# Kernel tuning notes

Hardware: AMD Instinct MI355X
Metric: run time of the kernel (lower is better)

## Reference

```python
import math
import jax, jax.numpy as jnp
from jax import lax
import numpy as np

D_MODEL = 1024
BATCH = 16
SEQ = 256
DEPTH = 2
DEC_BATCH = 2
DEC_SEQ = 4096
PAST_LEN = 256

GRID_W = 64
Q_BLOCK = 128
HEAD_DIM = 64
ROPE_THETA = 10000.0
A_HEADS = 4
A_KV_HEADS = 2
A_GROUP = A_HEADS // A_KV_HEADS
A_WIDTH = A_HEADS * HEAD_DIM
B_HEADS = 4
B_QK_DIM = 64
B_V_DIM = 2 * B_QK_DIM
B_WIDTH = B_HEADS * B_V_DIM
C_GROUPS = 4
C_GROUP_DIM = 64
C_WIDTH = C_GROUPS * C_GROUP_DIM
MIX_WIDTH = A_WIDTH + B_WIDTH + C_WIDTH
IN_SIZES = [A_HEADS * HEAD_DIM, A_KV_HEADS * HEAD_DIM, A_KV_HEADS * HEAD_DIM,
            B_HEADS * 2 * B_QK_DIM, B_HEADS * 2 * B_QK_DIM, B_HEADS * B_V_DIM, C_WIDTH]
IN_WIDTH = sum(IN_SIZES)
IN_SPLITS = [int(s) for s in np.cumsum(IN_SIZES)[:-1]]
FFN_DIM = 2816
N_MOD = 9
ALPHA = (2.0 * DEPTH) ** 0.25
BETA = (8.0 * DEPTH) ** -0.25
LN_EPS = 1e-5
RMS_EPS = 1e-6


def layer_norm(x, g, b):
    xf = x.astype(jnp.float32)
    mu = jnp.mean(xf, -1, keepdims=True)
    xc = xf - mu
    var = jnp.mean(xc * xc, -1, keepdims=True)
    return (xc * lax.rsqrt(var + LN_EPS) * g + b).astype(x.dtype)


def rms_norm(x, g):
    xf = x.astype(jnp.float32)
    y = xf * lax.rsqrt(jnp.mean(xf * xf, -1, keepdims=True) + RMS_EPS)
    return (y * g).astype(x.dtype)


def rope_tables(length):
    rows = length // GRID_W
    row = jnp.repeat(jnp.arange(rows), GRID_W).astype(jnp.float32)
    col = jnp.tile(jnp.arange(GRID_W), rows).astype(jnp.float32)
    half = HEAD_DIM // 2
    inv = 1.0 / (ROPE_THETA ** (jnp.arange(0, half, 2, dtype=jnp.float32) / half))
    ar = row[:, None] * inv
    ac = col[:, None] * inv
    cos = jnp.concatenate([jnp.cos(ar), jnp.cos(ar), jnp.cos(ac), jnp.cos(ac)], -1)
    sin = jnp.concatenate([jnp.sin(ar), jnp.sin(ar), jnp.sin(ac), jnp.sin(ac)], -1)
    return cos, sin


def _rot_half(y):
    q = y.shape[-1] // 2
    return jnp.concatenate([-y[..., q:], y[..., :q]], -1)


def apply_rope(x, cos, sin):
    half = HEAD_DIM // 2
    rot = jnp.concatenate([_rot_half(x[..., :half]), _rot_half(x[..., half:])], -1)
    out = x.astype(jnp.float32) * cos[:, None, :] + rot.astype(jnp.float32) * sin[:, None, :]
    return out.astype(x.dtype)


def sweep_queries(fn, q):
    b, length = q.shape[0], q.shape[1]
    nb = length // Q_BLOCK
    qb = jnp.moveaxis(q.reshape((b, nb, Q_BLOCK) + q.shape[2:]), 1, 0)
    out = jnp.moveaxis(lax.map(fn, qb), 0, 1)
    return out.reshape((b, length) + out.shape[3:])


def gqa_attention(q, k, v):
    scale = HEAD_DIM ** -0.5
    def blk(qb):
        s = jnp.einsum('bqhgd,bkhd->bhgqk', qb, k).astype(jnp.float32) * scale
        p = jax.nn.softmax(s, axis=-1)
        return jnp.einsum('bhgqk,bkhd->bqhgd', p.astype(v.dtype), v)
    return sweep_queries(blk, q)


def diff_attention(q, k, v, lam):
    scale = B_QK_DIM ** -0.5
    def blk(qb):
        s = jnp.einsum('bqhcd,bkhcd->bhcqk', qb, k).astype(jnp.float32) * scale
        p = jax.nn.softmax(s, axis=-1)
        w = p[:, :, 0] - lam * p[:, :, 1]
        return jnp.einsum('bhqk,bkhe->bqhe', w.astype(v.dtype), v)
    return sweep_queries(blk, q)


def fourier_mix(u):
    b, length, _ = u.shape
    ug = u.reshape(b, length, C_GROUPS, C_GROUP_DIM).astype(jnp.float32)
    f = jnp.fft.fft2(ug, axes=(1, 3), norm='ortho').real
    return f.reshape(b, length, C_WIDTH).astype(u.dtype)


def token_mix(h, w_in, g_qa, g_ka, lam, lam_init, g_subln, w_fourier, w_out, ctx):
    b, length, _ = h.shape
    proj = h @ w_in
    qa, ka, va, qb, kb, vb, uc = jnp.split(proj, IN_SPLITS, axis=-1)
    qa = rms_norm(qa.reshape(b, length, A_HEADS, HEAD_DIM), g_qa)
    ka = rms_norm(ka.reshape(b, length, A_KV_HEADS, HEAD_DIM), g_ka)
    va = va.reshape(b, length, A_KV_HEADS, HEAD_DIM)
    qb = qb.reshape(b, length, B_HEADS * 2, B_QK_DIM)
    kb = kb.reshape(b, length, B_HEADS * 2, B_QK_DIM)
    vb = vb.reshape(b, length, B_HEADS, B_V_DIM)
    if ctx is None:
        new = (ka, va, kb.reshape(b, length, B_HEADS, 2 * B_QK_DIM), vb)
        ka_all, va_all = ka, va
        kb_all = kb.reshape(b, length, B_HEADS, 2, B_QK_DIM)
        vb_all = vb
    else:
        cos, sin = rope_tables(length)
        qa = apply_rope(qa, cos, sin)
        ka = apply_rope(ka, cos, sin)
        qb = apply_rope(qb, cos, sin)
        kb = apply_rope(kb, cos, sin)
        c_ka, c_va, c_kb, c_vb = ctx
        lc = c_ka.shape[1]
        ka_all = jnp.concatenate([c_ka, ka], 1)
        va_all = jnp.concatenate([c_va, va], 1)
        kb_all = jnp.concatenate([c_kb.reshape(b, lc, B_HEADS, 2, B_QK_DIM),
                                  kb.reshape(b, length, B_HEADS, 2, B_QK_DIM)], 1)
        vb_all = jnp.concatenate([c_vb, vb], 1)
        new = None
    o_a = gqa_attention(qa.reshape(b, length, A_KV_HEADS, A_GROUP, HEAD_DIM), ka_all, va_all)
    o_a = o_a.reshape(b, length, A_WIDTH)
    o_b = diff_attention(qb.reshape(b, length, B_HEADS, 2, B_QK_DIM), kb_all, vb_all, lam)
    o_b = (rms_norm(o_b, g_subln) * (1.0 - lam_init)).reshape(b, length, B_WIDTH)
    o_c = fourier_mix(uc) @ w_fourier
    out = jnp.concatenate([o_a, o_b, o_c], -1) @ w_out
    return out, new


def swiglu(h, w_gu, w_down):
    g, u = jnp.split(h @ w_gu, 2, axis=-1)
    return (jax.nn.silu(g) * u) @ w_down


def trunk(x, cvec, caches, w_mod, b_mod, w_in, g_qa, g_ka, lam_q1, lam_k1, lam_q2, lam_k2,
          g_subln, w_fourier, w_out, w_ffn1_gu, w_ffn1_down, w_ffn2_gu, w_ffn2_down, ln_g, ln_b):
    new_list = []
    for l in range(DEPTH):
        mod = jax.nn.silu(cvec) @ w_mod[l] + b_mod[l]
        sh1, sc1, gt1, sh2, sc2, gt2, sh3, sc3, gt3 = [m[:, None, :] for m in jnp.split(mod, N_MOD, -1)]
        lam_init = 0.8 - 0.6 * math.exp(-0.3 * l)
        lam = (jnp.exp(jnp.sum(lam_q1[l].astype(jnp.float32) * lam_k1[l].astype(jnp.float32)))
               - jnp.exp(jnp.sum(lam_q2[l].astype(jnp.float32) * lam_k2[l].astype(jnp.float32)))
               + lam_init)
        f1 = swiglu(x * (1 + sc1) + sh1, w_ffn1_gu[l], w_ffn1_down[l])
        x = layer_norm(ALPHA * x + 0.5 * gt1 * f1, ln_g[l, 0], ln_b[l, 0])
        ctx = None if caches is None else tuple(cch[:, l] for cch in caches)
        mo, new = token_mix(x * (1 + sc2) + sh2, w_in[l], g_qa[l], g_ka[l], lam, lam_init,
                            g_subln[l], w_fourier[l], w_out[l], ctx)
        x = layer_norm(ALPHA * x + gt2 * mo, ln_g[l, 1], ln_b[l, 1])
        f2 = swiglu(x * (1 + sc3) + sh3, w_ffn2_gu[l], w_ffn2_down[l])
        x = layer_norm(ALPHA * x + 0.5 * gt3 * f2, ln_g[l, 2], ln_b[l, 2])
        if new is not None:
            new_list.append(new)
    return x, new_list


def setup_inputs(seed: int = 0) -> dict:
    key = jax.random.key(seed)
    ks = jax.random.split(key, 32)
    f32 = jnp.float32
    nrm = lambda k, s: jax.random.normal(k, s, f32)
    d = D_MODEL
    return {
        "x_prompt": nrm(ks[0], (BATCH, SEQ, d)),
        "x_sample": nrm(ks[1], (DEC_BATCH, DEC_SEQ, d)),
        "cache_a_k": nrm(ks[2], (DEC_BATCH, DEPTH, PAST_LEN, A_KV_HEADS, HEAD_DIM)),
        "cache_a_v": nrm(ks[3], (DEC_BATCH, DEPTH, PAST_LEN, A_KV_HEADS, HEAD_DIM)),
        "cache_b_k": nrm(ks[4], (DEC_BATCH, DEPTH, PAST_LEN, B_HEADS, 2 * B_QK_DIM)),
        "cache_b_v": nrm(ks[5], (DEC_BATCH, DEPTH, PAST_LEN, B_HEADS, B_V_DIM)),
        "c": nrm(ks[6], (DEC_BATCH, d)),
        "c_ctx": nrm(ks[7], (d,)),
        "w_mod": nrm(ks[8], (DEPTH, d, N_MOD * d)) * (0.5 * d ** -0.5),
        "b_mod": nrm(ks[9], (DEPTH, N_MOD * d)) * 0.01,
        "w_in": nrm(ks[10], (DEPTH, d, IN_WIDTH)) * d ** -0.5,
        "g_qa": 1.0 + 0.02 * nrm(ks[11], (DEPTH, HEAD_DIM)),
        "g_ka": 1.0 + 0.02 * nrm(ks[12], (DEPTH, HEAD_DIM)),
        "lam_q1": 0.1 * nrm(ks[13], (DEPTH, B_QK_DIM)),
        "lam_k1": 0.1 * nrm(ks[14], (DEPTH, B_QK_DIM)),
        "lam_q2": 0.1 * nrm(ks[15], (DEPTH, B_QK_DIM)),
        "lam_k2": 0.1 * nrm(ks[16], (DEPTH, B_QK_DIM)),
        "g_subln": 1.0 + 0.02 * nrm(ks[17], (DEPTH, B_V_DIM)),
        "w_fourier": nrm(ks[18], (DEPTH, C_WIDTH, C_WIDTH)) * C_WIDTH ** -0.5,
        "w_out": nrm(ks[19], (DEPTH, MIX_WIDTH, d)) * (BETA * MIX_WIDTH ** -0.5),
        "w_ffn1_gu": nrm(ks[20], (DEPTH, d, 2 * FFN_DIM)) * d ** -0.5,
        "w_ffn1_down": nrm(ks[21], (DEPTH, FFN_DIM, d)) * (BETA * FFN_DIM ** -0.5),
        "w_ffn2_gu": nrm(ks[22], (DEPTH, d, 2 * FFN_DIM)) * d ** -0.5,
        "w_ffn2_down": nrm(ks[23], (DEPTH, FFN_DIM, d)) * (BETA * FFN_DIM ** -0.5),
        "ln_g": 1.0 + 0.02 * nrm(ks[24], (DEPTH, 3, d)),
        "ln_b": 0.02 * nrm(ks[25], (DEPTH, 3, d)),
    }


def reference(x_prompt, x_sample, cache_a_k, cache_a_v, cache_b_k, cache_b_v, c, c_ctx,
              w_mod, b_mod, w_in, g_qa, g_ka, lam_q1, lam_k1, lam_q2, lam_k2, g_subln,
              w_fourier, w_out, w_ffn1_gu, w_ffn1_down, w_ffn2_gu, w_ffn2_down, ln_g, ln_b):
    weights = (w_mod, b_mod, w_in, g_qa, g_ka, lam_q1, lam_k1, lam_q2, lam_k2, g_subln,
               w_fourier, w_out, w_ffn1_gu, w_ffn1_down, w_ffn2_gu, w_ffn2_down, ln_g, ln_b)
    y_prompt, new = trunk(x_prompt, c_ctx[None, :], None, *weights)
    new_a_k = jnp.stack([n[0] for n in new], axis=1)
    new_a_v = jnp.stack([n[1] for n in new], axis=1)
    new_b_k = jnp.stack([n[2] for n in new], axis=1)
    new_b_v = jnp.stack([n[3] for n in new], axis=1)
    y_sample, _ = trunk(x_sample, c, (cache_a_k, cache_a_v, cache_b_k, cache_b_v), *weights)
    return (y_prompt, y_sample, new_a_k, new_a_v, new_b_k, new_b_v)
```

## Files before the change

### kernel.hip

```cpp
#include <hip/hip_runtime.h>
#include <hip/hip_cooperative_groups.h>
#include <cstdio>
#include <cstdint>
namespace cg = cooperative_groups;

#ifndef MK_PER_PHASE
#define MK_PER_PHASE 0
#endif

#define DI __device__ __forceinline__
#define LAS __attribute__((address_space(3)))
typedef unsigned short bf16_t;
typedef short bf16x8 __attribute__((ext_vector_type(8)));
typedef short s16x4 __attribute__((ext_vector_type(4)));
typedef float f32x4 __attribute__((ext_vector_type(4)));
typedef float f32x16 __attribute__((ext_vector_type(16)));
typedef unsigned u32x4 __attribute__((ext_vector_type(4)));
typedef unsigned u32x2 __attribute__((ext_vector_type(2)));
typedef __bf16 bf16x2_t __attribute__((ext_vector_type(2)));
typedef int v4i_t __attribute__((ext_vector_type(4)));
typedef int v8i_t __attribute__((ext_vector_type(8)));
typedef float f32x2_t __attribute__((ext_vector_type(2)));

DI unsigned pk2(float lo, float hi) { f32x2_t v = {lo, hi}; bf16x2_t b = __builtin_convertvector(v, bf16x2_t); return __builtin_bit_cast(unsigned, b); }
DI unsigned pk4f8(float a, float b, float c, float d) { int w = 0; w = __builtin_amdgcn_cvt_pk_fp8_f32(a, b, w, false); w = __builtin_amdgcn_cvt_pk_fp8_f32(c, d, w, true); return (unsigned)w; }
DI bf16_t f2bf(float f) { return (bf16_t)(pk2(f, 0.f) & 0xffffu); }
DI int otid() { int t = threadIdx.x; asm volatile("" : "+v"(t)); return t; }
template <int M> DI float shx(float v) { return __builtin_bit_cast(float, __builtin_amdgcn_ds_swizzle(__builtin_bit_cast(int, v), 0x1f | (M << 10))); }
DI float shx32(float v) { const int l = otid() & 63; return __builtin_bit_cast(float, __builtin_amdgcn_ds_bpermute((l ^ 32) << 2, __builtin_bit_cast(int, v))); }
DI float wave_sum(float v) { v += shx<1>(v); v += shx<2>(v); v += shx<4>(v); v += shx<8>(v); v += shx<16>(v); v += shx32(v); return v; }

constexpr int T = 12288, TP = 4096, D = 1024, FF = 2816, NIN = 2560, LKS = 4352;
constexpr float ALPHA = 1.41421356237f;
constexpr float H8_SCALE = 16.f, WGU8_SCALE = 256.f;
constexpr float QSCALE = 0.125f * 1.44269504089f;

constexpr size_t al256(size_t x) { return (x + 255) & ~(size_t)255; }
constexpr size_t WS_CTL = 0;
constexpr size_t WS_MOD = 16384;
constexpr size_t WS_ROPE = WS_MOD + al256(2 * 3 * 9216 * 4);
constexpr size_t WS_DFTP = WS_ROPE + 8192;
constexpr size_t WS_DFTS = WS_DFTP + 256 * 512 * 2;
constexpr size_t WS_WGU1 = WS_DFTS + (size_t)4096 * 8192 * 2;
constexpr size_t WS_WD1 = WS_WGU1 + (size_t)5632 * 1024 * 2;
constexpr size_t WS_WIN = WS_WD1 + (size_t)1024 * 2816 * 2;
constexpr size_t WS_WOUT = WS_WIN + (size_t)2560 * 1024 * 2;
constexpr size_t WS_WGU2 = WS_WOUT + (size_t)1024 * 1024 * 2;
constexpr size_t WS_WD2 = WS_WGU2 + (size_t)5632 * 1024 * 2;
constexpr size_t WS_X = WS_WD2 + (size_t)1024 * 2816 * 2;
constexpr size_t WS_KAS = WS_X + (size_t)T * D * 4;
constexpr size_t WS_VAS = WS_KAS + (size_t)2 * 2 * LKS * 64 * 2;
constexpr size_t WS_KBS = WS_VAS + (size_t)2 * 2 * LKS * 64 * 2;
constexpr size_t WS_VBS = WS_KBS + (size_t)2 * 8 * LKS * 64 * 2;
constexpr size_t WS_H = WS_VBS + (size_t)2 * 4 * 128 * LKS * 2;
constexpr size_t WS_R = WS_H + (size_t)T * D * 2;
constexpr size_t WS_ACT = WS_R;
constexpr size_t WS_QA = WS_R;
constexpr size_t WS_QB = WS_QA + (size_t)T * 256 * 2;
constexpr size_t WS_KAP = WS_QB + (size_t)T * 512 * 2;
constexpr size_t WS_VAP = WS_KAP + (size_t)16 * 2 * 256 * 64 * 2;
constexpr size_t WS_KBP = WS_VAP + (size_t)16 * 2 * 256 * 64 * 2;
constexpr size_t WS_VBP = WS_KBP + (size_t)16 * 8 * 256 * 64 * 2;
constexpr size_t WS_UTP = WS_VBP + (size_t)16 * 4 * 128 * 256 * 2;
constexpr size_t WS_UTS = WS_UTP + (size_t)4096 * 512 * 2;
constexpr size_t WS_MIX = WS_UTS + (size_t)512 * 8192 * 2;
constexpr size_t WS_FACC = WS_MIX + (size_t)T * D * 2;
constexpr size_t WS_REND = WS_FACC + (size_t)T * 256 * 4;
constexpr size_t WS_END = (WS_REND > WS_ACT + (size_t)T * FF * 2) ? WS_REND : WS_ACT + (size_t)T * FF * 2;

constexpr int LDS_RING = 131072, MISC_OFF = LDS_RING, LDS_BYTES = LDS_RING + 256;

struct KArgs { const float* in[26]; float* out; unsigned char* ws; int ph_lo, ph_hi; };
typedef const KArgs __attribute__((address_space(4)))* KP;

namespace pg8 {
constexpr int BM = 256, BK = 64, HALF = 128, HTB = HALF * BK * 2, STAGE_BYTES = 8 * HTB, NXCD = 8, WGM = 8;
DI int lds_byte(int r, int c) { const int st = (r >> 4) * 2 + (c >> 5), rr = r & 15, cc = c & 31, ob = rr * 64 + cc * 2; return st * 1024 + (ob ^ (((ob >> 9) & 1) << 5)); }
DI void stage_rc(int b, int& R, int& C) { const int st = b / 1024, sb = b % 1024, swz = sb ^ (((sb >> 9) & 1) << 5); R = (st >> 1) * 16 + swz / 64; C = (st & 1) * 32 + (swz % 64) / 2; }
DI int perm32(int rho) { const int n = rho >> 4, i = rho & 15; return 8 * (i >> 2) + 4 * n + (i & 3); }

struct Unit { int pm, pn, ko; };
struct Gemm { const bf16_t* A; const bf16_t* Bt; int ld, K; };

struct StaticOrder {
    int nM, nN, nwg, G, c;
    DI void init(int M, int N, int G_, int c_) { nM = M / BM; nN = N / BM; nwg = nM * nN; G = G_; c = c_; }
    DI bool next(int i, Unit& u) const {
// ... 61 lines not shown
    v8i_t At8[4], B08[2], B18[2];
    const char* cA = (const char*)g.A + (size_t)cur.pm * tstep + (size_t)cur.ko * 2; const char* cB = (const char*)g.Bt + (size_t)cur.pn * tstep + (size_t)cur.ko * 2;
    if constexpr (SP2) {
        PG8_STAGE(PG8_SB(0, 0), cB, voffB); PG8_STAGE(PG8_SB(0, 1), cB + hstep, voffB); PG8_STAGE(PG8_SA(0, 0), cA, voffA); PG8_STAGE(PG8_SA(0, 1), cA + hstep, voffA);
        if (wr == 1) PG8_BAR;
        PG8_WAIT_V(2); PG8_BAR;
        PG8_STAGE(PG8_SB(1, 0), cB + kstep, voffB); PG8_STAGE(PG8_SA(1, 0), cA + kstep, voffA); PG8_STAGE(PG8_SB(1, 1), cB + hstep + kstep, voffB);
        PG8_WAIT_V(6); PG8_BAR;
    } else {
        PG8_STAGE(PG8_SB(0, 0), cB, voffB); PG8_STAGE(PG8_SA(0, 0), cA, voffA); PG8_STAGE(PG8_SB(0, 1), cB + hstep, voffB); PG8_STAGE(PG8_SA(0, 1), cA + hstep, voffA);
        if (wr == 1) PG8_BAR;
        PG8_WAIT_V(4); PG8_BAR;
        PG8_STAGE(PG8_SB(1, 0), cB + kstep, voffB); PG8_STAGE(PG8_SA(1, 0), cA + kstep, voffA); PG8_STAGE(PG8_SB(1, 1), cB + hstep + kstep, voffB);
        PG8_WAIT_V(6); PG8_BAR;
    }
    for (;;) {
        const bool has_next = S.next(ui + 1, nxt);
        const char* nA = has_next ? (const char*)g.A + (size_t)nxt.pm * tstep + (size_t)nxt.ko * 2 : cA; const char* nB = has_next ? (const char*)g.Bt + (size_t)nxt.pn * tstep + (size_t)nxt.ko * 2 : cB;
#pragma clang loop unroll(disable)
        for (int t = 0; t < nt; t += 2) {
            const bool last = (t == nt - 2);
            const char* a1 = cA + (size_t)(t + 1) * kstep;
            const char* a2 = last ? nA : cA + (size_t)(t + 2) * kstep; const char* b2 = last ? nB : cB + (size_t)(t + 2) * kstep;
            const char* a3 = a2 + kstep; const char* b3 = b2 + kstep;
            if constexpr (SP2) {
            PG8_LDB(B0, 0, 0); PG8_LDB(B1, 0, 1); PG8_SCHED; PG8_LDA(At, 0, 0); PG8_STAGE(PG8_SA(1, 1), a1 + hstep, voffA);
            PG8_WAIT_V(8); PG8_WAIT_L(0); PG8_BAR; PG8_MMA(0, 0, At, B0); PG8_MMA(0, 1, At, B1); PG8_BAR; PG8_SCHED;
            PG8_LDA(At, 0, 1); PG8_STAGE(PG8_SB(0, 0), b2, voffB); PG8_STAGE(PG8_SB(0, 1), b2 + hstep, voffB); PG8_STAGE(PG8_SA(0, 0), a2, voffA);
            PG8_WAIT_V(8); PG8_WAIT_L(0); PG8_BAR; PG8_MMA(1, 0, At, B0); PG8_MMA(1, 1, At, B1); PG8_BAR; PG8_SCHED;
            PG8_LDB(B0, 1, 0); PG8_LDB(B1, 1, 1); PG8_SCHED; PG8_LDA(At, 1, 0); PG8_STAGE(PG8_SA(0, 1), a2 + hstep, voffA);
            PG8_WAIT_V(8); PG8_WAIT_L(0); PG8_BAR; PG8_MMA(0, 0, At, B0); PG8_MMA(0, 1, At, B1); PG8_BAR; PG8_SCHED;
            PG8_LDA(At, 1, 1); PG8_STAGE(PG8_SB(1, 0), b3, voffB); PG8_STAGE(PG8_SB(1, 1), b3 + hstep, voffB); PG8_STAGE(PG8_SA(1, 0), a3, voffA);
            PG8_WAIT_V(8); PG8_WAIT_L(0); PG8_BAR; PG8_MMA(1, 0, At, B0); PG8_MMA(1, 1, At, B1); PG8_BAR; PG8_SCHED;
            } else {
            PG8_LDB(B0, 0, 0); PG8_SCHED; PG8_LDA(At, 0, 0); PG8_STAGE(PG8_SA(1, 1), a1 + hstep, voffA);
            PG8_WAIT_L(8); PG8_BAR; PG8_WAIT_L(0); PG8_MMA(0, 0, At, B0); PG8_BAR; PG8_SCHED;
            PG8_LDB(B1, 0, 1); PG8_STAGE(PG8_SB(0, 0), b2, voffB);
            PG8_BAR; PG8_WAIT_L(0); PG8_MMA(0, 1, At, B1); PG8_BAR;
            PG8_LDA(At, 0, 1); PG8_STAGE(PG8_SA(0, 0), a2, voffA);
            PG8_BAR; PG8_WAIT_L(0); PG8_MMA(1, 0, At, B0); PG8_BAR; PG8_SCHED;
            PG8_STAGE(PG8_SB(0, 1), b2 + hstep, voffB);
            PG8_WAIT_V(6); PG8_BAR; PG8_MMA(1, 1, At, B1); PG8_BAR;
            PG8_LDB(B0, 1, 0); PG8_SCHED; PG8_LDA(At, 1, 0); PG8_STAGE(PG8_SA(0, 1), a2 + hstep, voffA);
            PG8_WAIT_L(8); PG8_BAR; PG8_WAIT_L(0); PG8_MMA(0, 0, At, B0); PG8_BAR; PG8_SCHED;
            PG8_LDB(B1, 1, 1); PG8_STAGE(PG8_SB(1, 0), b3, voffB);
            PG8_BAR; PG8_WAIT_L(0); PG8_MMA(0, 1, At, B1); PG8_BAR;
            PG8_LDA(At, 1, 1); PG8_STAGE(PG8_SA(1, 0), a3, voffA);
            PG8_BAR; PG8_WAIT_L(0); PG8_MMA(1, 0, At, B0); PG8_BAR; PG8_SCHED;
            PG8_STAGE(PG8_SB(1, 1), b3 + hstep, voffB);
            PG8_WAIT_V(6); PG8_BAR; PG8_MMA(1, 1, At, B1); PG8_BAR;
            }
        }
        if constexpr (ALIGN_EPI) { if (wr == 0) PG8_BAR; }
        E(acc, cur, wr, wc, fr, fq);
        if (!has_next) break;
#pragma unroll
        for (int a = 0; a < 2; ++a)
#pragma unroll
            for (int b = 0; b < 2; ++b)
#pragma unroll
                for (int m = 0; m < 4; ++m)
#pragma unroll
                    for (int n = 0; n < 2; ++n) acc[a][b][m][n] = (f32x4){0.f, 0.f, 0.f, 0.f};
        cur = nxt; cA = nA; cB = nB; ++ui;
        if constexpr (ALIGN_EPI) { if (wr == 1) PG8_BAR; }
    }
    PG8_WAIT_V(0);
    if constexpr (!ALIGN_EPI) { if (wr == 0) PG8_BAR; }
    PG8_BAR;
#undef PG8_SA
#undef PG8_SB
#undef PG8_STAGE
#undef PG8_LDA
#undef PG8_LDB
#undef PG8_MMA
#undef PG8_WAIT_V
#undef PG8_WAIT_L
#undef PG8_BAR
#undef PG8_SCHED
}

DI int mod_of_row_tile(int pm) { return pm < 16 ? 0 : 1 + ((pm - 16) >> 4); }

struct EpiGU {
    bf16_t* ACT; float osc;
    DI void operator()(const f32x4 (&acc)[2][2][4][2], const Unit& u, int wr, int wc, int fr_in, int fq_in) const {
        int fr = fr_in, fq = fq_in; asm volatile("" : "+v"(fr), "+v"(fq));
#pragma unroll
        for (int ai = 0; ai < 2; ++ai)
#pragma unroll
            for (int m = 0; m < 4; ++m) {
                const int row = u.pm * 256 + ai * 128 + wr * 64 + m * 16 + fr;
                float o[8];
#pragma unroll
                for (int n = 0; n < 2; ++n)
#pragma unroll
                    for (int j = 0; j < 4; ++j) { const float gg = acc[ai][0][m][n][j] * osc, uu = acc[ai][1][m][n][j] * osc;
                        const float sg = gg * __builtin_amdgcn_rcpf(1.f + __builtin_amdgcn_exp2f(-1.44269504089f * gg)); o[n * 4 + j] = sg * uu; }
                u32x4 w; w.x = pk2(o[0], o[1]); w.y = pk2(o[2], o[3]); w.z = pk2(o[4], o[5]); w.w = pk2(o[6], o[7]);
                *(u32x4*)(ACT + (size_t)row * FF + u.pn * 128 + wc * 32 + fq * 8) = w;
            }
    }
};

struct EpiRes {
    const float* srcP; const float* srcS; float* X; const float* gate; float coef;
    DI void operator()(const f32x4 (&acc)[2][2][4][2], const Unit& u, int wr, int wc, int fr_in, int fq_in) const {
        int fr = fr_in, fq = fq_in; asm volatile("" : "+v"(fr), "+v"(fq));
        const float* gt = gate + mod_of_row_tile(u.pm) * 9216;
        f32x4 gv[2][2];
#pragma unroll
        for (int bj = 0; bj < 2; ++bj)
#pragma unroll
            for (int n = 0; n < 2; ++n) gv[bj][n] = *(const f32x4*)(gt + u.pn * 256 + bj * 128 + wc * 32 + fq * 8 + n * 4) * coef;
#pragma unroll
        for (int ai = 0; ai < 2; ++ai)
#pragma unroll
            for (int m = 0; m < 4; ++m) {
                const int row = u.pm * 256 + ai * 128 + wr * 64 + m * 16 + fr;
                const float* sp = (row < TP) ? srcP + (size_t)row * D : srcS + (size_t)(row - TP) * D;
#pragma unroll
                for (int bj = 0; bj < 2; ++bj)
#pragma unroll
                    for (int n = 0; n < 2; ++n) { const int c = u.pn * 256 + bj * 128 + wc * 32 + fq * 8 + n * 4;
                        const f32x4 xv = *(const f32x4*)(sp + c);
                        *(f32x4*)(X + (size_t)row * D + c) = xv * ALPHA + gv[bj][n] * acc[ai][bj][m][n]; }
            }
    }
};

struct EpiFour {
    bf16_t* MIX; int mode;
    DI void operator()(const f32x4 (&acc)[2][2][4][2], const Unit& u, int wr, int wc, int fr_in, int fq_in) const {
        int fr = fr_in, fq = fq_in; asm volatile("" : "+v"(fr), "+v"(fq));
        const int tok0 = ((mode == 0) ? TP + u.pn * 4096 + u.pm * 256 : u.pn * 256) + wr * 64 + fr;
        bf16_t* p0 = MIX + (size_t)tok0 * D + 768 + wc * 32 + fq * 8;
#pragma unroll
        for (int ai = 0; ai < 2; ++ai)
#pragma unroll
            for (int m = 0; m < 4; ++m) {
                bf16_t* p = p0 + (size_t)(ai * 128 + m * 16) * D;
#pragma unroll
                for (int bj = 0; bj < 2; ++bj) {
                    u32x4 w; w.x = pk2(acc[ai][bj][m][0][0], acc[ai][bj][m][0][1]); w.y = pk2(acc[ai][bj][m][0][2], acc[ai][bj][m][0][3]);
                    w.z = pk2(acc[ai][bj][m][1][0], acc[ai][bj][m][1][1]); w.w = pk2(acc[ai][bj][m][1][2], acc[ai][bj][m][1][3]);
                    *(u32x4*)(p + bj * 128) = w;
                }
            }
    }
};

struct EpiIn {
    int l; const float* g_qa; const float* g_ka; float* out; unsigned char* ws;
    DI void operator()(const f32x4 (&acc)[2][2][4][2], const Unit& u, int wr, int wc, int fr_in, int fq_in) const {
        int fr = fr_in, fq = fq_in; asm volatile("" : "+v"(fr), "+v"(fq));
        const int t = u.pn; const bool prompt = u.pm < 16;
        const float* rope = (const float*)(ws + WS_ROPE);
        bf16_t* const QA = (bf16_t*)(ws + WS_QA); bf16_t* const QB = (bf16_t*)(ws + WS_QB); bf16_t* const KAS = (bf16_t*)(ws + WS_KAS); bf16_t* const VAS = (bf16_t*)(ws + WS_VAS);
        bf16_t* const KBS = (bf16_t*)(ws + WS_KBS); bf16_t* const VBS = (bf16_t*)(ws + WS_VBS); bf16_t* const KAP = (bf16_t*)(ws + WS_KAP); bf16_t* const VAP = (bf16_t*)(ws + WS_VAP);
        bf16_t* const KBP = (bf16_t*)(ws + WS_KBP); bf16_t* const VBP = (bf16_t*)(ws + WS_VBP); bf16_t* const UTP = (bf16_t*)(ws + WS_UTP); bf16_t* const UTS = (bf16_t*)(ws + WS_UTS);
        if (t >= 8) {
            const int cs = t - 8;
#pragma unroll
            for (int ai = 0; ai < 2; ++ai)
#pragma unroll
                for (int m = 0; m < 4; ++m) {
                    const int row = u.pm * 256 + ai * 128 + wr * 64 + m * 16 + fr;
                    bf16_t* base; size_t pitch;
                    if (prompt) { base = UTP + (size_t)(row >> 8) * 256 * 512 + cs * 256 + (row & 255); pitch = 512; }
                    else { const int rs = row - TP; base = UTS + (size_t)(rs >> 12) * 256 * 8192 + cs * 4096 + (rs & 4095); pitch = 8192; }
#pragma unroll
                    for (int bj = 0; bj < 2; ++bj)
#pragma unroll
                        for (int n = 0; n < 2; ++n)
#pragma unroll
                            for (int j = 0; j < 4; ++j) base[(size_t)(bj * 128 + wc * 32 + fq * 8 + n * 4 + j) * pitch] = f2bf(acc[ai][bj][m][n][j]);
                    __builtin_amdgcn_sched_barrier(0);
                }
            return;
        }
        const bool do_norm = (t == 0) || (t == 1 && wc < 2);
        const bool is_v = (t == 1 && wc >= 2) || t >= 6;
        const bool is_q = (t == 0) || t == 2 || t == 3;
        const bool do_rope = !prompt && !is_v;
        const float* gp = (t == 0 ? g_qa : g_ka) + l * 64 + fq * 8;
#pragma unroll
        for (int ai = 0; ai < 2; ++ai)
#pragma unroll
            for (int m = 0; m < 4; ++m) {
                const int row = u.pm * 256 + ai * 128 + wr * 64 + m * 16 + fr;
                int b, pos;
                if (prompt) { b = row >> 8; pos = row & 255; } else { const int rs = row - TP; b = rs >> 12; pos = rs & 4095; }
                float v[2][8];
#pragma unroll
                for (int bj = 0; bj < 2; ++bj)
#pragma unroll
                    for (int n = 0; n < 2; ++n)
#pragma unroll
                        for (int j = 0; j < 4; ++j) v[bj][n * 4 + j] = acc[ai][bj][m][n][j];
                if (do_norm) {
                    float ss = 0.f;
#pragma unroll
                    for (int bj = 0; bj < 2; ++bj)
#pragma unroll
                        for (int e = 0; e < 8; ++e) ss += v[bj][e] * v[bj][e];
                    ss += shx<16>(ss); ss += shx32(ss);
                    const float rs_ = rsqrtf(ss * (1.f / 64.f) + 1e-6f);
#pragma unroll
// ... 113 lines not shown
#pragma unroll
            for (int db = 0; db < NDB; ++db)
#pragma unroll
                for (int i = 0; i < 16; ++i) o[db][i] *= alpha;
#pragma unroll
            for (int i = 0; i < 16; ++i) { s0[i] -= dlt; s1[i] -= dlt; }
        }
        f32x2_t rs2 = {0.f, 0.f};
#pragma unroll
        for (int i = 0; i < 16; ++i) { s0[i] = __builtin_amdgcn_exp2f(s0[i]); s1[i] = __builtin_amdgcn_exp2f(s1[i]); }
#pragma unroll
        for (int i = 0; i < 8; ++i) { rs2 += (f32x2_t){s0[2 * i], s0[2 * i + 1]}; rs2 += (f32x2_t){s1[2 * i], s1[2 * i + 1]}; }
        lrun += rs2.x + rs2.y;
#pragma unroll
        for (int kb = 0; kb < 2; ++kb)
#pragma unroll
            for (int s2 = 0; s2 < 2; ++s2) {
                u32x4 pw;
                if (kb == 0) { pw.x = pk2(s0[8 * s2 + 0], s0[8 * s2 + 1]); pw.y = pk2(s0[8 * s2 + 2], s0[8 * s2 + 3]); pw.z = pk2(s0[8 * s2 + 4], s0[8 * s2 + 5]); pw.w = pk2(s0[8 * s2 + 6], s0[8 * s2 + 7]); }
                else { pw.x = pk2(s1[8 * s2 + 0], s1[8 * s2 + 1]); pw.y = pk2(s1[8 * s2 + 2], s1[8 * s2 + 3]); pw.z = pk2(s1[8 * s2 + 4], s1[8 * s2 + 5]); pw.w = pk2(s1[8 * s2 + 6], s1[8 * s2 + 7]); }
                const bf16x8 pf = __builtin_bit_cast(bf16x8, pw);
#pragma unroll
                for (int db = 0; db < NDB; ++db) {
                    const LAS unsigned char* vp = cb + KBYTES + (32 * db + r) * VROW + (32 * kb + 16 * s2 + 4 * h) * 2;
                    const u32x2 lo = *(const LAS u32x2*)vp, hi = *(const LAS u32x2*)(vp + 16);
                    const u32x4 vw = {lo.x, lo.y, hi.x, hi.y};
                    o[db] = __builtin_amdgcn_mfma_f32_32x32x16_bf16(__builtin_bit_cast(bf16x8, vw), pf, o[db], 0, 0, 0);
                }
                    }
        if (more) {
            *(LAS u32x4*)(nb + kwoff) = kreg;
#pragma unroll
            for (int i = 0; i < NV; ++i) { *(LAS u32x2*)(nb + vwoff + i * 64 * VROW) = (u32x2){vreg[i].x, vreg[i].y}; *(LAS u32x2*)(nb + vwoff + i * 64 * VROW + 8) = (u32x2){vreg[i].z, vreg[i].w}; }
        }
        __syncthreads();
    }
    lrun += shx32(lrun);
    const float inv = 1.f / lrun;
    bf16_t* orow = O + (size_t)(wave * 32 + r) * opitch;
#pragma unroll
    for (int db = 0; db < NDB; ++db)
#pragma unroll
        for (int g = 0; g < 4; ++g) {
            u32x2 w; w.x = pk2(o[db][4 * g] * inv, o[db][4 * g + 1] * inv); w.y = pk2(o[db][4 * g + 2] * inv, o[db][4 * g + 3] * inv);
            *(u32x2*)(orow + 32 * db + 8 * g + 4 * h) = w;
        }
}

template <int MODE> DI int srccol(int np) {
    if (MODE == 1) { const int pn = np >> 8, j = np & 255; return j < 128 ? 128 * pn + j : FF + 128 * pn + (j - 128); }
    if (MODE == 2) { const int t = np >> 8, p = np & 255; return 256 * t + 64 * ((p >> 5) & 3) + 32 * (p >> 7) + (p & 31); }
    return np;
}
DI void tr_item(const float* __restrict__ src, int Nsrc, int mode, int n0, int k0, bf16_t* __restrict__ dst, int ldd, LAS float* tile, int tid, bool f8) {
    const int nn = tid & 63, kq = tid >> 6;
    int sc0, sc1;
    if (mode == 1) { sc0 = srccol<1>(n0 + nn); sc1 = srccol<1>(n0 + nn + 64); } else if (mode == 2) { sc0 = srccol<2>(n0 + nn); sc1 = srccol<2>(n0 + nn + 64); } else { sc0 = n0 + nn; sc1 = n0 + nn + 64; }
    float v0[8], v1[8];
#pragma unroll
    for (int i = 0; i < 8; ++i) { const float* rp = src + (size_t)(k0 + kq + 8 * i) * Nsrc; v0[i] = rp[sc0]; v1[i] = rp[sc1]; }
#pragma unroll
    for (int i = 0; i < 8; ++i) { tile[(kq + 8 * i) * 129 + nn] = v0[i]; tile[(kq + 8 * i) * 129 + nn + 64] = v1[i]; }
    __syncthreads();
    const int n2 = tid >> 3, kc = tid & 7;
#pragma unroll
    for (int hh = 0; hh < 2; ++hh) {
        const int nr = n2 + 64 * hh;
        float t8[8];
#pragma unroll
        for (int e = 0; e < 8; ++e) t8[e] = tile[(8 * kc + e) * 129 + nr];
        if (f8) {
            u32x2 w; w.x = pk4f8(t8[0] * WGU8_SCALE, t8[1] * WGU8_SCALE, t8[2] * WGU8_SCALE, t8[3] * WGU8_SCALE); w.y = pk4f8(t8[4] * WGU8_SCALE, t8[5] * WGU8_SCALE, t8[6] * WGU8_SCALE, t8[7] * WGU8_SCALE);
            *(u32x2*)((unsigned char*)dst + (size_t)(n0 + nr) * ldd + k0 + 8 * kc) = w;
        } else {
            u32x4 w; w.x = pk2(t8[0], t8[1]); w.y = pk2(t8[2], t8[3]); w.z = pk2(t8[4], t8[5]); w.w = pk2(t8[6], t8[7]);
            *(u32x4*)(dst + (size_t)(n0 + nr) * ldd + k0 + 8 * kc) = w;
        }
    }
    __syncthreads();
}

DI void convert_layer(KP a, int l, LAS unsigned char* lds) {
    unsigned char* ws = a->ws; const int tid = otid(), G = gridDim.x;
    LAS float* tile = (LAS float*)(lds + 32768);
    LAS float* t64 = (LAS float*)(lds + 98304);
    __syncthreads();
    if (tid < 64) t64[tid] = cospif((float)tid * (1.f / 32.f));
    __syncthreads();
    for (int it = blockIdx.x; it < 2464; it += G) {
        const float* src; bf16_t* dst; int Nsrc, nkt, ldd, mode, j;
        if (it < 704) { j = it; src = a->in[20] + (size_t)l * D * 2 * FF; Nsrc = 2 * FF; nkt = 16; dst = (bf16_t*)(ws + WS_WGU1); ldd = D; mode = 1; }
        else if (it < 1056) { j = it - 704; src = a->in[21] + (size_t)l * FF * D; Nsrc = D; nkt = 44; dst = (bf16_t*)(ws + WS_WD1); ldd = FF; mode = 0; }
        else if (it < 1312) { j = it - 1056; src = a->in[10] + (size_t)l * D * 2304; Nsrc = 2304; nkt = 16; dst = (bf16_t*)(ws + WS_WIN); ldd = D; mode = 2; }
        else if (it < 1408) { j = it - 1312; src = a->in[19] + (size_t)l * D * D; Nsrc = D; nkt = 12; dst = (bf16_t*)(ws + WS_WOUT); ldd = D; mode = 0; }
        else if (it < 2112) { j = it - 1408; src = a->in[22] + (size_t)l * D * 2 * FF; Nsrc = 2 * FF; nkt = 16; dst = (bf16_t*)(ws + WS_WGU2); ldd = D; mode = 1; }
        else { j = it - 2112; src = a->in[23] + (size_t)l * FF * D; Nsrc = D; nkt = 44; dst = (bf16_t*)(ws + WS_WD2); ldd = FF; mode = 0; }
        tr_item(src, Nsrc, mode, (j / nkt) * 128, (j % nkt) * 64, dst, ldd, tile, tid, mode == 1);
    }
    { bf16_t* WinT = (bf16_t*)(ws + WS_WIN); LAS float* wt = tile;
      for (int it = blockIdx.x; it < 128; it += G) {
          const int cs = it & 1, kb = (it >> 1) & 15, g = it >> 5;
#pragma unroll
          for (int e = 0; e < 8; ++e) { const int idx = tid + 512 * e, kd = idx >> 6, cc = idx & 63; wt[kd * 65 + cc] = a->in[10][((size_t)l * D + kb * 64 + kd) * 2304 + 2048 + g * 64 + cc]; }
          __syncthreads();
          const int kd = tid & 63, kq = tid >> 6;
          float acc[8];
#pragma unroll
          for (int e = 0; e < 8; ++e) acc[e] = 0.f;
          for (int cc = 0; cc < 64; ++cc) {
              const float x = wt[kd * 65 + cc];
#pragma unroll
              for (int e = 0; e < 8; ++e) { const int idx = ((kq * 8 + e) * cc - (cs ? 16 : 0)) & 63; acc[e] += x * t64[idx]; }
          }
#pragma unroll
          for (int e = 0; e < 8; ++e) WinT[(size_t)(2048 + cs * 256 + g * 64 + kq * 8 + e) * D + kb * 64 + kd] = f2bf(acc[e]);
          __syncthreads();
      } }
    { bf16_t* WoutT = (bf16_t*)(ws + WS_WOUT); LAS float* wfs = tile; LAS float* red = (LAS float*)lds;
      for (int it = blockIdx.x; it < 256; it += G) {
          const int ib = it >> 4, nb = it & 15;
#pragma unroll
          for (int e = 0; e < 8; ++e) { const int idx = tid + 512 * e, i = idx >> 8, j = idx & 255; wfs[j * 17 + i] = a->in[18][((size_t)l * 256 + ib * 16 + i) * 256 + j]; }
          __syncthreads();
          const int w = tid >> 6, lane = tid & 63;
          const float* wo = a->in[19] + ((size_t)l * D + 768 + w * 32) * D + nb * 64 + lane;
          float acc[16];
#pragma unroll
          for (int i = 0; i < 16; ++i) acc[i] = 0.f;
#pragma unroll 8
          for (int jj = 0; jj < 32; ++jj) { const float x = wo[(size_t)jj * D];
#pragma unroll
              for (int i = 0; i < 16; ++i) acc[i] += x * wfs[(w * 32 + jj) * 17 + i]; }
#pragma unroll
          for (int i = 0; i < 16; ++i) red[(w * 16 + i) * 64 + lane] = acc[i];
          __syncthreads();
#pragma unroll
          for (int hh = 0; hh < 2; ++hh) { const int i = (tid >> 6) + 8 * hh; float sacc = 0.f;
#pragma unroll
              for (int q = 0; q < 8; ++q) sacc += red[(q * 16 + i) * 64 + lane];
              WoutT[(size_t)(nb * 64 + lane) * D + 768 + ib * 16 + i] = f2bf(sacc); }
          __syncthreads();
      } }
    { bf16_t* KAS = (bf16_t*)(ws + WS_KAS); bf16_t* VAS = (bf16_t*)(ws + WS_VAS); bf16_t* KBS = (bf16_t*)(ws + WS_KBS); bf16_t* VBS = (bf16_t*)(ws + WS_VBS);
      for (int i = blockIdx.x * 512 + tid; i < 2 * 256 * 1280; i += G * 512) {
          const int e = i % 1280, bp = i / 1280, b = bp >> 8, pos = bp & 255;
          const size_t cbase = (size_t)((b * 2 + l) * 256 + pos);
          if (e < 128) { const int kvh = e >> 6, d = e & 63; KAS[((size_t)(b * 2 + kvh) * LKS + pos) * 64 + d] = f2bf(a->in[2][cbase * 128 + e]); }
          else if (e < 256) { const int e2 = e - 128, kvh = e2 >> 6, d = e2 & 63; VAS[((size_t)(b * 2 + kvh) * 64 + d) * LKS + pos] = f2bf(a->in[3][cbase * 128 + e2]); }
          else if (e < 768) { const int e2 = e - 256, s = e2 >> 6, d = e2 & 63; KBS[((size_t)(b * 8 + s) * LKS + pos) * 64 + d] = f2bf(a->in[4][cbase * 512 + e2]); }
          else { const int e2 = e - 768, hh = e2 >> 7, d = e2 & 127; VBS[((size_t)(b * 4 + hh) * 128 + d) * LKS + pos] = f2bf(a->in[5][cbase * 512 + e2]); }
// ... 163 lines not shown
            asm volatile("s_waitcnt vmcnt(0)" ::: "memory");
            const unsigned og = xb_add(&bar[XB_TOP], 1u);
            const unsigned tg = og / nx;
            if (og + 1u == (tg + 1u) * nx) xb_add(&bar[XB_TOPGEN], 1u);
            else XB_SPIN(xb_ld(&bar[XB_TOPGEN]) == tg, bar);
            __builtin_amdgcn_fence(__ATOMIC_ACQUIRE, "agent");
            xb_add(&bar[XB_XGEN(b.x)], 1u);
            asm volatile("s_waitcnt vmcnt(0)" ::: "memory");
        } else {
            XB_SPIN(xb_ld(&bar[XB_XGEN(b.x)]) == gen, bar);
            __builtin_amdgcn_fence(__ATOMIC_ACQUIRE, "agent");
            asm volatile("s_waitcnt vmcnt(0)" ::: "memory");
        }
    }
    __syncthreads();
}

#ifndef PROBE_MASK
#define PROBE_MASK 0
#endif
constexpr int N_PHASES = 24;
#define PHM(i) ((MASK >> (i)) & 1)
template <int MASK> __global__ void __launch_bounds__(512) trunk_fwd(KArgs a_unused) {
    extern __shared__ __attribute__((aligned(16))) unsigned char lds_raw[];
    LAS unsigned char* lds = (LAS unsigned char*)lds_raw;
    cg::grid_group grid = cg::this_grid();
    const KP a0 = (KP)__builtin_amdgcn_kernarg_segment_ptr();
    unsigned char* ws = a0->ws;
    const int G = gridDim.x, c = blockIdx.x;
    float* X = (float*)(ws + WS_X); bf16_t* H = (bf16_t*)(ws + WS_H); bf16_t* ACT = (bf16_t*)(ws + WS_ACT); bf16_t* MIX = (bf16_t*)(ws + WS_MIX);
    const float* MOD = (const float*)(ws + WS_MOD);
    volatile LAS unsigned* misc = (volatile LAS unsigned*)(lds + MISC_OFF);
    if (threadIdx.x < 16) misc[threadIdx.x] = 0u;
    __syncthreads();
    XcdBarrier xbar = xcd_barrier_post((unsigned*)(ws + WS_CTL) + 64, misc + 8);
    const int ph_lo = a0->ph_lo, ph_hi = a0->ph_hi;
    int redo = 0;
    for (int ph = ph_lo; ph < ph_hi; ++ph) {
        const int tid = otid();
        KP a = a0; asm volatile("" : "+s"(a));
        int kbit; if (ph < 2) kbit = ph; else { const int k_ = (ph - 2) % 11; kbit = (k_ == 0 || k_ == 8) ? 2 : (k_ == 1 || k_ == 9 || k_ == 6) ? 3 : (k_ == 2 || k_ == 7 || k_ == 10) ? 4 : (k_ == 3) ? 5 : (k_ == 4) ? 7 : 8; }
        const int rep = redo;
        {
        if (ph == 0) { if (PHM(0)) p0_prologue(a, lds); }
        else if (ph == 1) { if (PHM(1)) p_modulate0(a); }
        else {
            const int l = (ph - 2) / 11, k = (ph - 2) % 11;
            const float* modl = MOD + (size_t)l * 3 * 9216;
            if (k == 0 || k == 8) { if (PHM(2)) {
                pg8::Gemm g{H, (const bf16_t*)(ws + (k == 0 ? WS_WGU1 : WS_WGU2)), D / 2, D / 2}; pg8::StaticOrder S; S.init(T, 2 * FF, G, c);
                pg8::EpiGU E{ACT, 1.f / (H8_SCALE * WGU8_SCALE)};
                pg8::gemm_phase<pg8::EpiGU, pg8::StaticOrder, true, true, true>(lds, g, S, E); }
            } else if (k == 1 || k == 9 || k == 6) { if (PHM(3)) {
                pg8::Gemm g; pg8::EpiRes E;
                if (k == 6) { g = pg8::Gemm{MIX, (const bf16_t*)(ws + WS_WOUT), D, D}; E = pg8::EpiRes{X, X + (size_t)TP * D, X, modl + 5 * 1024, 1.0f}; }
                else { g = pg8::Gemm{ACT, (const bf16_t*)(ws + (k == 1 ? WS_WD1 : WS_WD2)), FF, FF};
                    const bool first = (l == 0 && k == 1);
                    E = pg8::EpiRes{first ? a->in[0] : X, first ? a->in[1] : X + (size_t)TP * D, X, modl + (k == 1 ? 2 : 8) * 1024, 0.5f}; }
                pg8::StaticOrder S; S.init(T, D, G, c);
                pg8::gemm_phase<pg8::EpiRes, pg8::StaticOrder, true, true>(lds, g, S, E); }
            } else if (k == 2 || k == 7 || k == 10) { if (PHM(4)) {
                const int which = (k == 2) ? 0 : (k == 7 ? 1 : 2);
                const float* lg = a->in[24] + (size_t)(l * 3 + which) * D; const float* lb = a->in[25] + (size_t)(l * 3 + which) * D;
                const bool final_ = (l == 1 && k == 10);
                const float* modn = (k == 2) ? modl + 3 * 1024 : (k == 7) ? modl + 6 * 1024 : (final_ ? nullptr : MOD + (size_t)(l + 1) * 3 * 9216);
                p_layernorm(X, final_ ? a->out : X, H, lg, lb, modn, which != 0);
                if (k == 10 && l == 0) convert_layer(a, 1, lds); }
            } else if (k == 3) { if (PHM(5)) {
                pg8::Gemm g{H, (const bf16_t*)(ws + WS_WIN), D, D}; pg8::StaticOrder S; S.init(T, NIN, G, c);
                pg8::EpiIn E{l, a->in[11], a->in[12], a->out, ws};
                pg8::gemm_phase<pg8::EpiIn, pg8::StaticOrder, true, true>(lds, g, S, E); }
            } else if (k == 4) {
                if (PHM(6) && (rep == 0 || ((PROBE_MASK >> 6) & 1))) {
#pragma clang loop unroll(disable)
                    for (int pass = 0; pass < 2; ++pass) {
                        const bool sp = pass == 0;
                        pg8::Gemm g{(const bf16_t*)(ws + (sp ? WS_DFTS : WS_DFTP)), (const bf16_t*)(ws + (sp ? WS_UTS : WS_UTP)), sp ? 8192 : 512, sp ? 8192 : 512};
                        pg8::FourOrder S{G, c, sp ? 32 : 16, pass}; pg8::EpiFour E{MIX, pass};
                        pg8::gemm_phase<pg8::EpiFour, pg8::FourOrder, true, true>(lds, g, S, E);
                    }
                }
                volatile LAS int* qslot = (volatile LAS int*)(lds + MISC_OFF);
                unsigned* ctr = (unsigned*)(ws + WS_CTL) + l + 2 * rep;
                const bf16_t* QA = (const bf16_t*)(ws + WS_QA); const bf16_t* QB = (const bf16_t*)(ws + WS_QB);
                bf16_t* OBT = (bf16_t*)(ws + WS_H);
                if (PHM(7) && (rep == 0 || ((PROBE_MASK >> 7) & 1))) for (;;) {
                    __syncthreads();
                    if (tid == 0) *qslot = (int)atomicAdd(ctr, 1u);
                    __syncthreads();
                    const int idx = *qslot;
                    if (idx >= 576) break;
                    const bf16_t *Qp, *Kp, *Vp; bf16_t* Op; int qpitch, Lk; bool wide;
                    if (idx < 256) { const int b = idx >> 7, s = (idx >> 4) & 7, qb = idx & 15; const size_t tok0 = TP + b * 4096 + qb * 256; wide = true; qpitch = 512; Lk = LKS;
                        Qp = QB + tok0 * 512 + s * 64; Kp = (const bf16_t*)(ws + WS_KBS) + (size_t)(b * 8 + s) * LKS * 64; Vp = (const bf16_t*)(ws + WS_VBS) + (size_t)(b * 4 + (s >> 1)) * 128 * LKS; Op = OBT + tok0 * D + s * 128; }
                    else if (idx < 384) { const int i = idx - 256, b = i >> 6, hq = (i >> 4) & 3, qb = i & 15; const size_t tok0 = TP + b * 4096 + qb * 256; wide = false; qpitch = 256; Lk = LKS;
                        Qp = QA + tok0 * 256 + hq * 64; Kp = (const bf16_t*)(ws + WS_KAS) + (size_t)(b * 2 + (hq >> 1)) * LKS * 64; Vp = (const bf16_t*)(ws + WS_VAS) + (size_t)(b * 2 + (hq >> 1)) * 64 * LKS; Op = MIX + tok0 * D + hq * 64; }
                    else if (idx < 512) { const int i = idx - 384, b = i >> 3, s = i & 7; const size_t tok0 = b * 256; wide = true; qpitch = 512; Lk = 256;
                        Qp = QB + tok0 * 512 + s * 64; Kp = (const bf16_t*)(ws + WS_KBP) + (size_t)(b * 8 + s) * 256 * 64; Vp = (const bf16_t*)(ws + WS_VBP) + (size_t)(b * 4 + (s >> 1)) * 128 * 256; Op = OBT + tok0 * D + s * 128; }
                    else { const int i = idx - 512, b = i >> 2, hq = i & 3; const size_t tok0 = b * 256; wide = false; qpitch = 256; Lk = 256;
                        Qp = QA + tok0 * 256 + hq * 64; Kp = (const bf16_t*)(ws + WS_KAP) + (size_t)(b * 2 + (hq >> 1)) * 256 * 64; Vp = (const bf16_t*)(ws + WS_VAP) + (size_t)(b * 2 + (hq >> 1)) * 64 * 256; Op = MIX + tok0 * D + hq * 64; }
                    if (wide) attn_unit<128>(Qp, qpitch, Kp, Vp, Lk, Op, D, lds); else attn_unit<64>(Qp, qpitch, Kp, Vp, Lk, Op, D, lds);
                }
            } else if (k == 5) {
                if (PHM(8)) p_combine(a, l);
            }
        }
        }
        if (ph + 1 < ph_hi || (PROBE_MASK && redo == 0)) { if (ph == 0 && redo == 0 && !((PROBE_MASK >> 0) & 1)) grid.sync(); else if (ph == 0 && redo == 1) grid.sync(); else xcd_barrier(xbar); }
        if ((((PROBE_MASK >> kbit) & 1) || (kbit == 7 && ((PROBE_MASK >> 6) & 1))) && redo == 0) { redo = 1; --ph; } else redo = 0;
    }
}

typedef void (*kern_t)(KArgs);
// ... 40 lines not shown
```

Before: 1.854 ms.

## Quantize FFN down-projection to FP8 for activations and weights

The gate/up epilogue now writes the SwiGLU activation as scaled FP8 instead of bf16. The down-projection weights are likewise converted to FP8 with their own scale, so the down GEMMs run through the FP8 path with half the K stride in bytes, and the residual epilogue folds the scales back in. This halves the activation write and read traffic and uses higher-rate FP8 matrix instructions. The cost is lower precision in the FFN output. Epilogues also now compute lane-fragment indices from the thread id rather than taking them as arguments.

```diff
diff --git a/kernel.hip b/kernel.hip
--- a/kernel.hip
+++ b/kernel.hip
@@ -32,7 +32,7 @@
 
 constexpr int T = 12288, TP = 4096, D = 1024, FF = 2816, NIN = 2560, LKS = 4352;
 constexpr float ALPHA = 1.41421356237f;
-constexpr float H8_SCALE = 16.f, WGU8_SCALE = 256.f;
+constexpr float H8_SCALE = 16.f, WGU8_SCALE = 256.f, ACT8_SCALE = 4.f, WD8_SCALE = 2048.f;
 constexpr float QSCALE = 0.125f * 1.44269504089f;
 
 constexpr size_t al256(size_t x) { return (x + 255) & ~(size_t)255; }
@@ -200,7 +200,7 @@
             }
         }
         if constexpr (ALIGN_EPI) { if (wr == 0) PG8_BAR; }
-        E(acc, cur, wr, wc, fr, fq);
+        E(acc, cur, wr, wc, 0, 0);
         if (!has_next) break;
 #pragma unroll
         for (int a = 0; a < 2; ++a)
@@ -233,7 +233,7 @@
 struct EpiGU {
     bf16_t* ACT; float osc;
     DI void operator()(const f32x4 (&acc)[2][2][4][2], const Unit& u, int wr, int wc, int fr_in, int fq_in) const {
-        int fr = fr_in, fq = fq_in; asm volatile("" : "+v"(fr), "+v"(fq));
+        (void)fr_in; (void)fq_in; const int ln_ = otid() & 63; const int fr = ln_ & 15, fq = ln_ >> 4;
 #pragma unroll
         for (int ai = 0; ai < 2; ++ai)
 #pragma unroll
@@ -245,8 +245,8 @@
 #pragma unroll
                     for (int j = 0; j < 4; ++j) { const float gg = acc[ai][0][m][n][j] * osc, uu = acc[ai][1][m][n][j] * osc;
                         const float sg = gg * __builtin_amdgcn_rcpf(1.f + __builtin_amdgcn_exp2f(-1.44269504089f * gg)); o[n * 4 + j] = sg * uu; }
-                u32x4 w; w.x = pk2(o[0], o[1]); w.y = pk2(o[2], o[3]); w.z = pk2(o[4], o[5]); w.w = pk2(o[6], o[7]);
-                *(u32x4*)(ACT + (size_t)row * FF + u.pn * 128 + wc * 32 + fq * 8) = w;
+                u32x2 w; w.x = pk4f8(o[0] * ACT8_SCALE, o[1] * ACT8_SCALE, o[2] * ACT8_SCALE, o[3] * ACT8_SCALE); w.y = pk4f8(o[4] * ACT8_SCALE, o[5] * ACT8_SCALE, o[6] * ACT8_SCALE, o[7] * ACT8_SCALE);
+                *(u32x2*)((unsigned char*)ACT + (size_t)row * FF + u.pn * 128 + wc * 32 + fq * 8) = w;
             }
     }
 };
@@ -254,7 +254,7 @@
 struct EpiRes {
     const float* srcP; const float* srcS; float* X; const float* gate; float coef;
     DI void operator()(const f32x4 (&acc)[2][2][4][2], const Unit& u, int wr, int wc, int fr_in, int fq_in) const {
-        int fr = fr_in, fq = fq_in; asm volatile("" : "+v"(fr), "+v"(fq));
+        (void)fr_in; (void)fq_in; const int ln_ = otid() & 63; const int fr = ln_ & 15, fq = ln_ >> 4;
         const float* gt = gate + mod_of_row_tile(u.pm) * 9216;
         f32x4 gv[2][2];
 #pragma unroll
@@ -280,7 +280,7 @@
 struct EpiFour {
     bf16_t* MIX; int mode;
     DI void operator()(const f32x4 (&acc)[2][2][4][2], const Unit& u, int wr, int wc, int fr_in, int fq_in) const {
-        int fr = fr_in, fq = fq_in; asm volatile("" : "+v"(fr), "+v"(fq));
+        (void)fr_in; (void)fq_in; const int ln_ = otid() & 63; const int fr = ln_ & 15, fq = ln_ >> 4;
         const int tok0 = ((mode == 0) ? TP + u.pn * 4096 + u.pm * 256 : u.pn * 256) + wr * 64 + fr;
         bf16_t* p0 = MIX + (size_t)tok0 * D + 768 + wc * 32 + fq * 8;
 #pragma unroll
@@ -301,7 +301,7 @@
 struct EpiIn {
     int l; const float* g_qa; const float* g_ka; float* out; unsigned char* ws;
     DI void operator()(const f32x4 (&acc)[2][2][4][2], const Unit& u, int wr, int wc, int fr_in, int fq_in) const {
-        int fr = fr_in, fq = fq_in; asm volatile("" : "+v"(fr), "+v"(fq));
+        (void)fr_in; (void)fq_in; const int ln_ = otid() & 63; const int fr = ln_ & 15, fq = ln_ >> 4;
         const int t = u.pn; const bool prompt = u.pm < 16;
         const float* rope = (const float*)(ws + WS_ROPE);
         bf16_t* const QA = (bf16_t*)(ws + WS_QA); bf16_t* const QB = (bf16_t*)(ws + WS_QB); bf16_t* const KAS = (bf16_t*)(ws + WS_KAS); bf16_t* const VAS = (bf16_t*)(ws + WS_VAS);
@@ -521,7 +521,7 @@
     if (MODE == 2) { const int t = np >> 8, p = np & 255; return 256 * t + 64 * ((p >> 5) & 3) + 32 * (p >> 7) + (p & 31); }
     return np;
 }
-DI void tr_item(const float* __restrict__ src, int Nsrc, int mode, int n0, int k0, bf16_t* __restrict__ dst, int ldd, LAS float* tile, int tid, bool f8) {
+DI void tr_item(const float* __restrict__ src, int Nsrc, int mode, int n0, int k0, bf16_t* __restrict__ dst, int ldd, LAS float* tile, int tid, bool f8, float f8s) {
     const int nn = tid & 63, kq = tid >> 6;
     int sc0, sc1;
     if (mode == 1) { sc0 = srccol<1>(n0 + nn); sc1 = srccol<1>(n0 + nn + 64); } else if (mode == 2) { sc0 = srccol<2>(n0 + nn); sc1 = srccol<2>(n0 + nn + 64); } else { sc0 = n0 + nn; sc1 = n0 + nn + 64; }
@@ -539,7 +539,7 @@
 #pragma unroll
         for (int e = 0; e < 8; ++e) t8[e] = tile[(8 * kc + e) * 129 + nr];
         if (f8) {
-            u32x2 w; w.x = pk4f8(t8[0] * WGU8_SCALE, t8[1] * WGU8_SCALE, t8[2] * WGU8_SCALE, t8[3] * WGU8_SCALE); w.y = pk4f8(t8[4] * WGU8_SCALE, t8[5] * WGU8_SCALE, t8[6] * WGU8_SCALE, t8[7] * WGU8_SCALE);
+            u32x2 w; w.x = pk4f8(t8[0] * f8s, t8[1] * f8s, t8[2] * f8s, t8[3] * f8s); w.y = pk4f8(t8[4] * f8s, t8[5] * f8s, t8[6] * f8s, t8[7] * f8s);
             *(u32x2*)((unsigned char*)dst + (size_t)(n0 + nr) * ldd + k0 + 8 * kc) = w;
         } else {
             u32x4 w; w.x = pk2(t8[0], t8[1]); w.y = pk2(t8[2], t8[3]); w.z = pk2(t8[4], t8[5]); w.w = pk2(t8[6], t8[7]);
@@ -557,14 +557,14 @@
     if (tid < 64) t64[tid] = cospif((float)tid * (1.f / 32.f));
     __syncthreads();
     for (int it = blockIdx.x; it < 2464; it += G) {
-        const float* src; bf16_t* dst; int Nsrc, nkt, ldd, mode, j;
+        const float* src; bf16_t* dst; int Nsrc, nkt, ldd, mode, j; bool f8 = true;
         if (it < 704) { j = it; src = a->in[20] + (size_t)l * D * 2 * FF; Nsrc = 2 * FF; nkt = 16; dst = (bf16_t*)(ws + WS_WGU1); ldd = D; mode = 1; }
         else if (it < 1056) { j = it - 704; src = a->in[21] + (size_t)l * FF * D; Nsrc = D; nkt = 44; dst = (bf16_t*)(ws + WS_WD1); ldd = FF; mode = 0; }
-        else if (it < 1312) { j = it - 1056; src = a->in[10] + (size_t)l * D * 2304; Nsrc = 2304; nkt = 16; dst = (bf16_t*)(ws + WS_WIN); ldd = D; mode = 2; }
-        else if (it < 1408) { j = it - 1312; src = a->in[19] + (size_t)l * D * D; Nsrc = D; nkt = 12; dst = (bf16_t*)(ws + WS_WOUT); ldd = D; mode = 0; }
+        else if (it < 1312) { j = it - 1056; src = a->in[10] + (size_t)l * D * 2304; Nsrc = 2304; nkt = 16; dst = (bf16_t*)(ws + WS_WIN); ldd = D; mode = 2; f8 = false; }
+        else if (it < 1408) { j = it - 1312; src = a->in[19] + (size_t)l * D * D; Nsrc = D; nkt = 12; dst = (bf16_t*)(ws + WS_WOUT); ldd = D; mode = 0; f8 = false; }
         else if (it < 2112) { j = it - 1408; src = a->in[22] + (size_t)l * D * 2 * FF; Nsrc = 2 * FF; nkt = 16; dst = (bf16_t*)(ws + WS_WGU2); ldd = D; mode = 1; }
         else { j = it - 2112; src = a->in[23] + (size_t)l * FF * D; Nsrc = D; nkt = 44; dst = (bf16_t*)(ws + WS_WD2); ldd = FF; mode = 0; }
-        tr_item(src, Nsrc, mode, (j / nkt) * 128, (j % nkt) * 64, dst, ldd, tile, tid, mode == 1);
+        tr_item(src, Nsrc, mode, (j / nkt) * 128, (j % nkt) * 64, dst, ldd, tile, tid, f8, f8 ? (mode == 1 ? WGU8_SCALE : WD8_SCALE) : 1.f);
     }
     { bf16_t* WinT = (bf16_t*)(ws + WS_WIN); LAS float* wt = tile;
       for (int it = blockIdx.x; it < 128; it += G) {
@@ -834,13 +834,14 @@
                 pg8::EpiGU E{ACT, 1.f / (H8_SCALE * WGU8_SCALE)};
                 pg8::gemm_phase<pg8::EpiGU, pg8::StaticOrder, true, true, true>(lds, g, S, E); }
             } else if (k == 1 || k == 9 || k == 6) { if (PHM(3)) {
-                pg8::Gemm g; pg8::EpiRes E;
-                if (k == 6) { g = pg8::Gemm{MIX, (const bf16_t*)(ws + WS_WOUT), D, D}; E = pg8::EpiRes{X, X + (size_t)TP * D, X, modl + 5 * 1024, 1.0f}; }
-                else { g = pg8::Gemm{ACT, (const bf16_t*)(ws + (k == 1 ? WS_WD1 : WS_WD2)), FF, FF};
+                pg8::StaticOrder S; S.init(T, D, G, c);
+                if (k == 6) { pg8::Gemm g{MIX, (const bf16_t*)(ws + WS_WOUT), D, D}; pg8::EpiRes E{X, X + (size_t)TP * D, X, modl + 5 * 1024, 1.0f};
+                    pg8::gemm_phase<pg8::EpiRes, pg8::StaticOrder, true, true, false>(lds, g, S, E); }
+                else { pg8::Gemm g{ACT, (const bf16_t*)(ws + (k == 1 ? WS_WD1 : WS_WD2)), FF / 2, FF / 2};
                     const bool first = (l == 0 && k == 1);
-                    E = pg8::EpiRes{first ? a->in[0] : X, first ? a->in[1] : X + (size_t)TP * D, X, modl + (k == 1 ? 2 : 8) * 1024, 0.5f}; }
-                pg8::StaticOrder S; S.init(T, D, G, c);
-                pg8::gemm_phase<pg8::EpiRes, pg8::StaticOrder, true, true>(lds, g, S, E); }
+                    pg8::EpiRes E{first ? a->in[0] : X, first ? a->in[1] : X + (size_t)TP * D, X, modl + (k == 1 ? 2 : 8) * 1024, 0.5f / (ACT8_SCALE * WD8_SCALE)};
+                    pg8::gemm_phase<pg8::EpiRes, pg8::StaticOrder, true, true, true>(lds, g, S, E); }
+                }
             } else if (k == 2 || k == 7 || k == 10) { if (PHM(4)) {
                 const int which = (k == 2) ? 0 : (k == 7 ? 1 : 2);
                 const float* lg = a->in[24] + (size_t)(l * 3 + which) * D; const float* lb = a->in[25] + (size_t)(l * 3 + which) * D;
```

Result: faster. 1.738 ms (-6.3%).
